# Kernel tuning notes

Measured on AMD Instinct MI355X. Metric: run time of the kernel, lower is better.

## Reference

```python
"""Two layers of a conditioned hybrid decoder trunk, run for a prompt group and a sample group
that share the same weights.

Each layer has two sub-layers:
  1. Parallel head-group mixer: chunked gMLP spatial gating | HGRN2 gated linear recurrence |
     Conformer convolution module. One combined input projection feeds all groups and one
     output projection reads their concatenated outputs.
  2. Squared-ReLU MLP.
Every sub-layer uses sandwich RMSNorm plus an adaLN shift/scale/gate computed from the
per-sequence conditioning vector:
  x <- x + gate * RMSNorm_post(f(RMSNorm_pre(x) * (1 + scale) + shift)).

Inputs:
  x_prompt   (BATCH, SEQ, D_MODEL)          positions 0..SEQ-1
  x_sample   (DEC_BATCH, DEC_SEQ, D_MODEL)  positions PAST_LEN..PAST_LEN+DEC_SEQ-1
  state_hgrn (DEPTH, DEC_BATCH, B_HEADS, B_KEY_DIM, B_VAL_DIM)  HGRN2 matrix state
  state_conv (DEPTH, DEC_BATCH, C_CONV - 1, C_WIDTH)  last GLU-output rows (conv input)
  c_prompt   (BATCH, D_MODEL), c_sample (DEC_BATCH, D_MODEL)  conditioning vectors
  weights stacked over a leading DEPTH axis.
Returns the tuple:
  y_prompt      (BATCH, SEQ, D_MODEL)
  y_sample      (DEC_BATCH, DEC_SEQ, D_MODEL)
  hgrn_prompt   (DEPTH, BATCH, B_HEADS, B_KEY_DIM, B_VAL_DIM)
  hgrn_sample   (DEPTH, DEC_BATCH, B_HEADS, B_KEY_DIM, B_VAL_DIM)
  conv_prompt   (DEPTH, BATCH, C_CONV - 1, C_WIDTH)
  conv_sample   (DEPTH, DEC_BATCH, C_CONV - 1, C_WIDTH)
  gmlp_v_sample (DEPTH, DEC_BATCH, DEC_SEQ, A_WIDTH)   v rows of the new 128-chunk
"""
import jax, jax.numpy as jnp
from jax import lax
import numpy as np

D_MODEL = 1024
BATCH = 8
SEQ = 2048
DEPTH = 2
DEC_BATCH = 128
DEC_SEQ = 4

D_MIX = D_MODEL
A_HEADS = 4
A_HEAD_DIM = D_MIX // 16
A_WIDTH = A_HEADS * A_HEAD_DIM
A_CHUNK = 128
B_HEADS = 8
B_KEY_DIM = D_MIX // 16
B_VAL_DIM = D_MIX // 16
B_KEY_WIDTH = B_HEADS * B_KEY_DIM
B_WIDTH = B_HEADS * B_VAL_DIM
B_CHUNK = 16
C_WIDTH = D_MIX // 4
C_CONV = 31
D_FF = 4 * D_MODEL
N_IN = 2 * A_WIDTH + 2 * B_KEY_WIDTH + 2 * B_WIDTH + 2 * C_WIDTH
EPS = 1e-6


def _rmsnorm(x, g):
    xf = x.astype(jnp.float32)
    y = xf * lax.rsqrt(jnp.mean(xf * xf, axis=-1, keepdims=True) + EPS)
    return (y * g.astype(jnp.float32)).astype(x.dtype)


def _layernorm(x, g, b):
    xf = x.astype(jnp.float32)
    xc = xf - jnp.mean(xf, axis=-1, keepdims=True)
    y = xc * lax.rsqrt(jnp.mean(xc * xc, axis=-1, keepdims=True) + EPS)
    return (y * g.astype(jnp.float32) + b.astype(jnp.float32)).astype(x.dtype)


def _chunk_gmlp(z, ln_g, ln_b, w_s, b_s):
    n, L, _ = z.shape
    z = jax.nn.gelu(z, approximate=False)
    u, v = jnp.split(z, 2, axis=-1)
    v = _layernorm(v, ln_g, ln_b)
    lc = min(L, A_CHUNK)
    nc = L // lc
    vh = v.reshape(n, nc, lc, A_HEADS, A_HEAD_DIM)
    mask = jnp.tril(jnp.ones((lc, lc), dtype=bool))
    w = jnp.where(mask, w_s[:, :lc, :lc], 0).astype(v.dtype)
    bias = b_s[:, :lc].T[None, None, :, :, None].astype(v.dtype)
    mixed = jnp.einsum('hts,ncshd->ncthd', w, vh) + bias
    return u * mixed.reshape(n, L, A_WIDTH), v


def _hgrn2(zq, zf, zi, zg, lb, gn_g, s0):
    f32 = jnp.float32
    n, L, _ = zq.shape
    q = (jax.nn.silu(zq.astype(f32)) * B_KEY_DIM ** -0.5).reshape(n, L, B_HEADS, B_KEY_DIM)
    f = lb.astype(f32) + (1.0 - lb.astype(f32)) * jax.nn.sigmoid(zf.astype(f32))
    logf = jnp.log(f).reshape(n, L, B_HEADS, B_KEY_DIM)
    k = (1.0 - f).reshape(n, L, B_HEADS, B_KEY_DIM)
    v = zi.astype(f32).reshape(n, L, B_HEADS, B_VAL_DIM)
    nchunk = -(-L // B_CHUNK)
    pad = nchunk * B_CHUNK - L

    def to_chunks(a):
        a = jnp.pad(a, ((0, 0), (0, pad), (0, 0), (0, 0)))
        return a.reshape(n, nchunk, B_CHUNK, B_HEADS, a.shape[-1]).transpose(1, 0, 3, 2, 4)

    mask = jnp.tril(jnp.ones((B_CHUNK, B_CHUNK), dtype=bool))

    def step(S, xs):
        qc, kc, vc, lfc = xs
        b = jnp.cumsum(lfc, axis=2)
        q_in = qc * jnp.exp(b)
        k_in = kc * jnp.exp(-b)
        scores = jnp.where(mask, jnp.einsum('nhtk,nhsk->nhts', q_in, k_in), 0.0)
        o = jnp.einsum('nhtk,nhkv->nhtv', q_in, S) + jnp.einsum('nhts,nhsv->nhtv', scores, vc)
        b_last = b[:, :, -1:, :]
        S = jnp.exp(b_last[:, :, 0, :, None]) * S + jnp.einsum('nhsk,nhsv->nhkv', kc * jnp.exp(b_last - b), vc)
        return S, o

    S, o = lax.scan(step, s0.astype(f32), (to_chunks(q), to_chunks(k), to_chunks(v), to_chunks(logf)))
    o = o.transpose(1, 0, 3, 2, 4).reshape(n, nchunk * B_CHUNK, B_HEADS, B_VAL_DIM)[:, :L]
    o = _rmsnorm(o, gn_g.reshape(B_HEADS, B_VAL_DIM)).reshape(n, L, B_WIDTH)
    o = o * jax.nn.silu(zg.astype(f32))
    return o.astype(zq.dtype), S


def _conformer_conv(z, buf, w_dw, b_dw, ln_g, ln_b):
    a, gate = jnp.split(z, 2, axis=-1)
    xg = a * jax.nn.sigmoid(gate)
    xx = jnp.concatenate([buf.astype(xg.dtype), xg], axis=1)
    y = lax.conv_general_dilated(
        xx, w_dw[:, None, :].astype(xg.dtype), window_strides=(1,), padding='VALID',
        dimension_numbers=('NWC', 'WIO', 'NWC'), feature_group_count=C_WIDTH)
    y = y + b_dw.astype(xg.dtype)
    y = jax.nn.silu(_layernorm(y, ln_g, ln_b))
    return y, xx[:, -(C_CONV - 1):]


def _trunk(x, c, s_hgrn, s_conv, lb_all, w_ada, b_ada, g_pre_mix, g_post_mix, g_pre_mlp, g_post_mlp,
           w_in, a_ln_g, a_ln_b, a_w_s, a_b_s, b_gn_g, c_w_dw, c_b_dw, c_ln_g, c_ln_b,
           w_out, w_up, w_down):
    sizes = [2 * A_WIDTH, B_KEY_WIDTH, B_KEY_WIDTH, B_WIDTH, B_WIDTH, 2 * C_WIDTH]
    split_at = [int(s) for s in np.cumsum(sizes)[:-1]]
    hg_out, cv_out, v_out = [], [], []
    for l in range(DEPTH):
        mod = jax.nn.silu(c) @ w_ada[l] + b_ada[l]
        sh1, sc1, gt1, sh2, sc2, gt2 = [m[:, None, :] for m in jnp.split(mod, 6, axis=-1)]
        h = _rmsnorm(x, g_pre_mix[l]) * (1.0 + sc1) + sh1
        z = h @ w_in[l]
        za, zq, zf, zi, zg, zc = jnp.split(z, split_at, axis=-1)
        ya, v_rows = _chunk_gmlp(za, a_ln_g[l], a_ln_b[l], a_w_s[l], a_b_s[l])
        yb, S = _hgrn2(zq, zf, zi, zg, lb_all[l], b_gn_g[l], s_hgrn[l])
        yc, buf = _conformer_conv(zc, s_conv[l], c_w_dw[l], c_b_dw[l], c_ln_g[l], c_ln_b[l])
        y = jnp.concatenate([ya, yb, yc], axis=-1) @ w_out[l]
        x = x + gt1 * _rmsnorm(y, g_post_mix[l])
        h = _rmsnorm(x, g_pre_mlp[l]) * (1.0 + sc2) + sh2
        y = jnp.square(jax.nn.relu(h @ w_up[l])) @ w_down[l]
        x = x + gt2 * _rmsnorm(y, g_post_mlp[l])
        hg_out.append(S.astype(s_hgrn.dtype))
        cv_out.append(buf.astype(s_conv.dtype))
        v_out.append(v_rows)
    return x, jnp.stack(hg_out), jnp.stack(cv_out), jnp.stack(v_out)


def setup_inputs(seed: int = 0) -> dict:
    key = jax.random.key(seed)
    ks = iter(jax.random.split(key, 32))
    nrm = lambda shape, s=1.0: jax.random.normal(next(ks), shape, jnp.float32) * s
    return {
        'x_prompt': nrm((BATCH, SEQ, D_MODEL)),
        'x_sample': nrm((DEC_BATCH, DEC_SEQ, D_MODEL)),
        'state_hgrn': nrm((DEPTH, DEC_BATCH, B_HEADS, B_KEY_DIM, B_VAL_DIM), 0.5),
        'state_conv': nrm((DEPTH, DEC_BATCH, C_CONV - 1, C_WIDTH), 0.5),
        'c_prompt': nrm((BATCH, D_MODEL)),
        'c_sample': nrm((DEC_BATCH, D_MODEL)),
        'w_ada': nrm((DEPTH, D_MODEL, 6 * D_MODEL), D_MODEL ** -0.5),
        'b_ada': nrm((DEPTH, 6 * D_MODEL), 0.01),
        'g_pre_mix': 1.0 + nrm((DEPTH, D_MODEL), 0.05),
        'g_post_mix': 1.0 + nrm((DEPTH, D_MODEL), 0.05),
        'g_pre_mlp': 1.0 + nrm((DEPTH, D_MODEL), 0.05),
        'g_post_mlp': 1.0 + nrm((DEPTH, D_MODEL), 0.05),
        'w_in': nrm((DEPTH, D_MODEL, N_IN), D_MODEL ** -0.5),
        'a_ln_g': 1.0 + nrm((DEPTH, A_WIDTH), 0.05),
        'a_ln_b': nrm((DEPTH, A_WIDTH), 0.02),
        'a_w_s': nrm((DEPTH, A_HEADS, A_CHUNK, A_CHUNK), A_CHUNK ** -0.5),
        'a_b_s': 1.0 + nrm((DEPTH, A_HEADS, A_CHUNK), 0.1),
        'b_lb': nrm((DEPTH, B_KEY_WIDTH), 1.0),
        'b_gn_g': 1.0 + nrm((DEPTH, B_WIDTH), 0.05),
        'c_w_dw': nrm((DEPTH, C_CONV, C_WIDTH), C_CONV ** -0.5),
        'c_b_dw': nrm((DEPTH, C_WIDTH), 0.02),
        'c_ln_g': 1.0 + nrm((DEPTH, C_WIDTH), 0.05),
        'c_ln_b': nrm((DEPTH, C_WIDTH), 0.02),
        'w_out': nrm((DEPTH, D_MIX, D_MODEL), D_MIX ** -0.5),
        'w_up': nrm((DEPTH, D_MODEL, D_FF), D_MODEL ** -0.5),
        'w_down': nrm((DEPTH, D_FF, D_MODEL), D_FF ** -0.5),
    }


def reference(x_prompt, x_sample, state_hgrn, state_conv, c_prompt, c_sample,
              w_ada, b_ada, g_pre_mix, g_post_mix, g_pre_mlp, g_post_mlp,
              w_in, a_ln_g, a_ln_b, a_w_s, a_b_s, b_lb, b_gn_g,
              c_w_dw, c_b_dw, c_ln_g, c_ln_b, w_out, w_up, w_down):
    lb_all = jnp.cumsum(jax.nn.softmax(b_lb.astype(jnp.float32), axis=0), axis=0)
    lb_all = lb_all - lb_all[0:1]
    weights = (w_ada, b_ada, g_pre_mix, g_post_mix, g_pre_mlp, g_post_mlp,
               w_in, a_ln_g, a_ln_b, a_w_s, a_b_s, b_gn_g, c_w_dw, c_b_dw, c_ln_g, c_ln_b,
               w_out, w_up, w_down)
    nb = x_prompt.shape[0]
    hg0 = jnp.zeros((DEPTH, nb, B_HEADS, B_KEY_DIM, B_VAL_DIM), x_prompt.dtype)
    cv0 = jnp.zeros((DEPTH, nb, C_CONV - 1, C_WIDTH), x_prompt.dtype)
    y_prompt, hgrn_prompt, conv_prompt, _ = _trunk(x_prompt, c_prompt, hg0, cv0, lb_all, *weights)
    y_sample, hgrn_sample, conv_sample, gmlp_v_sample = _trunk(
        x_sample, c_sample, state_hgrn, state_conv, lb_all, *weights)
    return (y_prompt, y_sample, hgrn_prompt, hgrn_sample, conv_prompt, conv_sample, gmlp_v_sample)
```

## Files before the change

### kernel.hip

```cpp
#include <hip/hip_runtime.h>
#include <hip/hip_cooperative_groups.h>
#include <cstdio>
#include <cstdint>
namespace cg = cooperative_groups;
namespace pg8 {
#define PG8_LAS __attribute__((address_space(3)))
typedef unsigned short bf16_t;
typedef short bf16x8 __attribute__((ext_vector_type(8)));
typedef float f32x4 __attribute__((ext_vector_type(4)));
typedef unsigned u32x4 __attribute__((ext_vector_type(4)));
constexpr int BM = 256, BK = 64, HALF = 128, HTB = HALF * BK * 2  , STAGE_BYTES = 8 * HTB, NXCD = 8, WGM = 8;

__host__ __device__ __forceinline__ int lds_byte(int r, int c) { const int st = (r >> 4) * 2 + (c >> 5), rr = r & 15, cc = c & 31, ob = rr * 64 + cc * 2; return st * 1024 + (ob ^ (((ob >> 9) & 1) << 5)); }
__host__ __device__ __forceinline__ void stage_rc(int b, int& R, int& C) { const int st = b / 1024, sb = b % 1024, swz = sb ^ (((sb >> 9) & 1) << 5); R = (st >> 1) * 16 + swz / 64; C = (st & 1) * 32 + (swz % 64) / 2; }
__host__ __device__ __forceinline__ int perm32(int rho) { const int n = rho >> 4, i = rho & 15; return 8 * (i >> 2) + 4 * n + (i & 3); }

struct Unit { int pm, pn; };
struct Gemm { const bf16_t* A; const bf16_t* Bt; int M, N, K; };

struct StaticOrder {
    int nM, nN, nwg, G, c;
    __host__ __device__ void init(int M, int N, int G_, int c_) { nM = M / BM; nN = N / BM; nwg = nM * nN; G = G_; c = c_; }
    __host__ __device__ bool next(int i, Unit& u) const {
        const long L = (long)i * G + c; if (L >= nwg) return false;
// ... 139 lines not shown
#undef PG8_SA
#undef PG8_SB
#undef PG8_STAGE
#undef PG8_LDA
#undef PG8_LDB
#undef PG8_MMA
#undef PG8_WAIT_V
#undef PG8_WAIT_L
#undef PG8_BAR
#undef PG8_SCHED
}
}

constexpr int DM = 1024, NB = 8, SEQ = 2048, NS = 128, DSEQ = 4, NIN = 3072, DFF = 4096;
constexpr int TP = NB * SEQ, TS = NS * DSEQ, T = TP + TS, NSEQ = NB + NS;
constexpr int Z_A = 0, Z_Q = 512, Z_F = 1024, Z_I = 1536, Z_G = 2048, Z_C = 2560;
constexpr int Y_A = 0, Y_B = 256, Y_C = 768;
constexpr int MODLD = 2 * 6 * DM;
constexpr float EPS = 1e-6f;
constexpr int HSEG = 128, NSEGS = SEQ / HSEG, HCH = HSEG / 16;
constexpr size_t O_Y = 0, O_HP = (size_t)T * DM, O_HS = O_HP + (size_t)2 * NB * 8 * 4096, O_CP = O_HS + (size_t)2 * NS * 8 * 4096,
                 O_CS = O_CP + (size_t)2 * NB * 30 * 256, O_GV = O_CS + (size_t)2 * NS * 30 * 256;
constexpr size_t MiB = 1u << 20;
constexpr size_t WS_AADA = 1 * MiB, WS_MOD = 2 * MiB, WS_WIN = 9 * MiB, WS_WOUT = 21 * MiB, WS_WUP = 25 * MiB, WS_WDN = 41 * MiB,
                 WS_HY = 57 * MiB, WS_Z = 90 * MiB, WS_YMIX = 189 * MiB, WS_U = 90 * MiB, WS_WADA = 90 * MiB, WS_SEGL = 222 * MiB, WS_SEGD = 238 * MiB, WS_END = 239 * MiB;
constexpr int LDS_BYTES = 147456, NWAVES = 8;

#define LAS __attribute__((address_space(3)))
typedef unsigned short bf16;
typedef float f32x4 __attribute__((ext_vector_type(4)));
typedef short s16x8 __attribute__((ext_vector_type(8)));
typedef short s16x4 __attribute__((ext_vector_type(4)));
typedef unsigned u32x2 __attribute__((ext_vector_type(2)));
typedef unsigned u32x4 __attribute__((ext_vector_type(4)));
#define LDS_FENCE() asm volatile("s_waitcnt lgkmcnt(0)" ::: "memory")

__device__ __forceinline__ float bf2f(unsigned b) { return __uint_as_float(b << 16); }
typedef float f32x2_t __attribute__((ext_vector_type(2))); typedef __bf16 bf16x2_t __attribute__((ext_vector_type(2)));
__device__ __forceinline__ unsigned pk2(float lo, float hi) { f32x2_t v = {lo, hi}; bf16x2_t b = __builtin_convertvector(v, bf16x2_t); return __builtin_bit_cast(unsigned, b); }
__device__ __forceinline__ unsigned f2bf(float f) { return pk2(f, 0.f) & 0xffffu; }
template <int CTRL> __device__ __forceinline__ float dpp_(float x) { return __builtin_bit_cast(float, __builtin_amdgcn_mov_dpp(__builtin_bit_cast(int, x), CTRL, 0xf, 0xf, true)); }
__device__ __forceinline__ float row16_sum(float v) {
    v += dpp_<0xB1>(v); v += dpp_<0x4E>(v); v += dpp_<0x141>(v); v += dpp_<0x128>(v); return v;
}
__device__ __forceinline__ float wave_sum(float v) {
    v = row16_sum(v);
    auto s = __builtin_amdgcn_permlane16_swap(__float_as_uint(v), __float_as_uint(v), false, false);
    v = __uint_as_float(s[0]) + __uint_as_float(s[1]);
    auto t = __builtin_amdgcn_permlane32_swap(__float_as_uint(v), __float_as_uint(v), false, false);
    return __uint_as_float(t[0]) + __uint_as_float(t[1]);
}
__device__ __forceinline__ float frcp(float x) { return __builtin_amdgcn_rcpf(x); }
__device__ __forceinline__ float sigmoidf_(float x) { return frcp(1.f + __expf(-x)); }
__device__ __forceinline__ float siluf_(float x) { return x * sigmoidf_(x); }
__device__ __forceinline__ float geluf_(float v) {
    const float t = frcp(fabsf(v) * 0.2316418882f + 1.0f);
    float q = t * 0.5307027145f + (-0.7265760135f); q = q * t + 0.7107068705f; q = q * t + (-0.142248368f); q = q * t + 0.127414796f; q = q * t;
    const float e = __builtin_amdgcn_exp2f(v * v * (-0.72134752044f));
    const float m = v * (q * e);
    return v < 0.f ? m : v - m;
}
__device__ __forceinline__ void unpack4(u32x2 r, float (&v)[4]) { v[0] = bf2f(r.x & 0xffffu); v[1] = bf2f(r.x >> 16); v[2] = bf2f(r.y & 0xffffu); v[3] = bf2f(r.y >> 16); }

struct Args { const float* in[26]; float* out; unsigned char* ws; };
enum { I_XP = 0, I_XS, I_SH, I_SC, I_CP, I_CS, I_WADA, I_BADA, I_GPRE1, I_GPOST1, I_GPRE2, I_GPOST2, I_WIN, I_ALNG, I_ALNB, I_AWS, I_ABS, I_BLB, I_BGN,
       I_CW, I_CB, I_CLNG, I_CLNB, I_WOUT, I_WUP, I_WDN };

__device__ __forceinline__ int seq_of_row(int r) { return r < TP ? (r >> 11) : NB + ((r - TP) >> 2); }

__device__ __forceinline__ void p0_transpose_item(const float* W, int K, int N, bf16* WT, int item, int lane) {
    const int nblk = N / 64, kb = item / nblk, nb = item % nblk, k0 = 64 * kb, n = 64 * nb + lane;
    const float* src = W + (size_t)k0 * N + n;
    float v[64];
#pragma unroll
    for (int i = 0; i < 64; ++i) v[i] = __builtin_nontemporal_load(src + (size_t)i * N);
    bf16* dst = WT + (size_t)n * K + k0;
#pragma unroll
    for (int g = 0; g < 8; ++g) { u32x4 o; o.x = pk2(v[8 * g], v[8 * g + 1]); o.y = pk2(v[8 * g + 2], v[8 * g + 3]); o.z = pk2(v[8 * g + 4], v[8 * g + 5]); o.w = pk2(v[8 * g + 6], v[8 * g + 7]);
        *(u32x4*)(dst + 8 * g) = o; }
}
constexpr int I_IN = 16 * 48, I_OUT = 16 * 16, I_UP = 16 * 64, I_DN = 64 * 16, I_ADA = 16 * 96;
constexpr int N_LATE0 = I_OUT + I_UP + I_DN, N_LATE1 = I_IN + I_OUT + I_UP + I_DN;
__device__ __forceinline__ void late_item(const Args& a, int lyr, int r, int lane) {
    unsigned char* ws = a.ws; const int l = lyr & 1;
    if (lyr == 2) { p0_transpose_item(a.in[I_WIN] + (size_t)DM * NIN, DM, NIN, (bf16*)(ws + WS_WIN) + (size_t)NIN * DM, r, lane); return; }
    if (r < I_OUT) { p0_transpose_item(a.in[I_WOUT] + (size_t)l * DM * DM, DM, DM, (bf16*)(ws + WS_WOUT) + (size_t)l * DM * DM, r, lane); return; } r -= I_OUT;
    if (r < I_UP) { p0_transpose_item(a.in[I_WUP] + (size_t)l * DM * DFF, DM, DFF, (bf16*)(ws + WS_WUP) + (size_t)l * DFF * DM, r, lane); return; } r -= I_UP;
    p0_transpose_item(a.in[I_WDN] + (size_t)l * DFF * DM, DFF, DM, (bf16*)(ws + WS_WDN) + (size_t)l * DM * DFF, r, lane);
}
__device__ __forceinline__ void p0_prologue(const Args& a, LAS unsigned char* lds, int gw, int NGW, int wave, int lane) {
    for (int it = gw; it < I_IN; it += NGW) p0_transpose_item(a.in[I_WIN], DM, NIN, (bf16*)(a.ws + WS_WIN), it, lane);
}

__device__ __forceinline__ const float* modp(const Args& a, int seq, int l, int part) { return (const float*)(a.ws + WS_MOD) + (size_t)seq * MODLD + (l * 6 + part) * DM; }
__device__ __forceinline__ void modulate_store(const f32x4 (&x)[4], const float* g, const float* sc, const float* sh, bf16* hrow, int lane) {
    float ss = 0.f;
#pragma unroll
    for (int j = 0; j < 4; ++j) ss += (x[j][0] * x[j][0] + x[j][1] * x[j][1]) + (x[j][2] * x[j][2] + x[j][3] * x[j][3]);
    const float rstd = rsqrtf(wave_sum(ss) * (1.f / DM) + EPS);
#pragma unroll
    for (int j = 0; j < 4; ++j) { const f32x4 gv = ((const f32x4*)g)[lane + 64 * j], sv = ((const f32x4*)sc)[lane + 64 * j], hv = ((const f32x4*)sh)[lane + 64 * j];
        const f32x4 h = x[j] * rstd * gv * (sv + 1.f) + hv; u32x2 w; w.x = pk2(h[0], h[1]); w.y = pk2(h[2], h[3]); ((u32x2*)hrow)[lane + 64 * j] = w; }
}
template <int MODE>
__device__ __forceinline__ void norm_rows(const float* xin, float* xout, bf16* hy, int nrows, const float* gate, const float* gpost, const float* gnext, const float* sc, const float* sh, int lane) {
    f32x4 cA[4], cB[4], cC[4];
#pragma unroll
    for (int j = 0; j < 4; ++j) {
        if (MODE != 0) cA[j] = ((const f32x4*)gate)[lane + 64 * j] * ((const f32x4*)gpost)[lane + 64 * j];
        if (MODE != 2) { cB[j] = ((const f32x4*)gnext)[lane + 64 * j] * (((const f32x4*)sc)[lane + 64 * j] + 1.f); cC[j] = ((const f32x4*)sh)[lane + 64 * j]; } }
    f32x4 x[4]; u32x2 yr[4];
#pragma unroll
    for (int j = 0; j < 4; ++j) { x[j] = __builtin_nontemporal_load((const f32x4*)xin + lane + 64 * j); if (MODE != 0) yr[j] = __builtin_nontemporal_load((const u32x2*)hy + lane + 64 * j); }
    for (int i = 0; i < nrows; ++i) {
        f32x4 nx[4]; u32x2 nyr[4];
        if (i + 1 < nrows) {
#pragma unroll
            for (int j = 0; j < 4; ++j) { nx[j] = __builtin_nontemporal_load((const f32x4*)(xin + (size_t)(i + 1) * DM) + lane + 64 * j); if (MODE != 0) nyr[j] = __builtin_nontemporal_load((const u32x2*)(hy + (size_t)(i + 1) * DM) + lane + 64 * j); } }
        if (MODE != 0) {
            f32x4 y[4]; float ss = 0.f;
#pragma unroll
            for (int j = 0; j < 4; ++j) { float t[4]; unpack4(yr[j], t); y[j] = (f32x4){t[0], t[1], t[2], t[3]}; ss += (t[0] * t[0] + t[1] * t[1]) + (t[2] * t[2] + t[3] * t[3]); }
            const float rstd = rsqrtf(wave_sum(ss) * (1.f / DM) + EPS);
#pragma unroll
            for (int j = 0; j < 4; ++j) { x[j] = x[j] + cA[j] * (y[j] * rstd); __builtin_nontemporal_store(x[j], (f32x4*)(xout + (size_t)i * DM) + lane + 64 * j); }
        }
        if (MODE != 2) {
            float ss = 0.f;
#pragma unroll
            for (int j = 0; j < 4; ++j) ss += (x[j][0] * x[j][0] + x[j][1] * x[j][1]) + (x[j][2] * x[j][2] + x[j][3] * x[j][3]);
            const float rstd = rsqrtf(wave_sum(ss) * (1.f / DM) + EPS);
#pragma unroll
            for (int j = 0; j < 4; ++j) { const f32x4 h = x[j] * rstd * cB[j] + cC[j]; u32x2 w; w.x = pk2(h[0], h[1]); w.y = pk2(h[2], h[3]); ((u32x2*)(hy + (size_t)i * DM))[lane + 64 * j] = w; }
        }
        if (i + 1 < nrows) {
#pragma unroll
            for (int j = 0; j < 4; ++j) { x[j] = nx[j]; if (MODE != 0) yr[j] = nyr[j]; } }
    }
}
__device__ __forceinline__ void prenorm0_phase(const Args& a, int gw, int NGW, int lane) {
    bf16* HY = (bf16*)(a.ws + WS_HY);
    for (int r0 = gw * 8; r0 < TP; r0 += NGW * 8) { const int s = r0 >> 11;
        norm_rows<0>(a.in[I_XP] + (size_t)r0 * DM, nullptr, HY + (size_t)r0 * DM, 8, nullptr, nullptr, a.in[I_GPRE1], modp(a, s, 0, 1), modp(a, s, 0, 0), lane); }
    for (int q = NGW - 1 - gw; q < TS; q += NGW) { const int s = NB + (q >> 2);
        norm_rows<0>(a.in[I_XS] + (size_t)q * DM, nullptr, HY + (size_t)(TP + q) * DM, 1, nullptr, nullptr, a.in[I_GPRE1], modp(a, s, 0, 1), modp(a, s, 0, 0), lane); }
}
template <int L, int WHICH>
__device__ __forceinline__ void postnorm_phase(const Args& a, int gw, int NGW, int lane) {
    constexpr int l = L, which = WHICH;
    bf16* HY = (bf16*)(a.ws + WS_HY);
    const float* gpost = a.in[which == 0 ? I_GPOST1 : I_GPOST2] + (size_t)l * DM;
    constexpr bool from_input = (l == 0 && which == 0);
    constexpr bool has_next = (which == 0) || (l + 1 < 2);
    constexpr int nl = which == 0 ? l : (l + 1 < 2 ? l + 1 : l);
    constexpr int MODE = has_next ? 1 : 2;
    const float* gnext = a.in[which == 0 ? I_GPRE2 : I_GPRE1] + (size_t)nl * DM;
    for (int r0 = gw * 8; r0 < TP; r0 += NGW * 8) { const int s = r0 >> 11;
        const float* xin = from_input ? a.in[I_XP] + (size_t)r0 * DM : a.out + (size_t)r0 * DM;
        norm_rows<MODE>(xin, a.out + (size_t)r0 * DM, HY + (size_t)r0 * DM, 8, modp(a, s, l, which == 0 ? 2 : 5), gpost, gnext, modp(a, s, nl, which == 0 ? 4 : 1), modp(a, s, nl, which == 0 ? 3 : 0), lane); }
    for (int q = NGW - 1 - gw; q < TS; q += NGW) { const int s = NB + (q >> 2); const int r = TP + q;
        const float* xin = from_input ? a.in[I_XS] + (size_t)q * DM : a.out + (size_t)r * DM;
        norm_rows<MODE>(xin, a.out + (size_t)r * DM, HY + (size_t)r * DM, 1, modp(a, s, l, which == 0 ? 2 : 5), gpost, gnext, modp(a, s, nl, which == 0 ? 4 : 1), modp(a, s, nl, which == 0 ? 3 : 0), lane); }
}

constexpr int VT_LD = 136;
template <int HALF> __device__ __forceinline__ void gmlp_chunk(const Args& a, int l, int chunk, LAS unsigned char* lds, int wave, int lane) {
    constexpr int NR = HALF ? 16 : 12, TT0 = HALF ? 6 : 0, TT1 = HALF ? 8 : 6;
    const bf16* Z = (const bf16*)(a.ws + WS_Z); bf16* Y = (bf16*)(a.ws + WS_YMIX);
    LAS bf16* vT = (LAS bf16*)lds;
    const int r0 = chunk * 128, fr = lane & 15, fq = lane >> 4;
    const f32x4 lg = ((const f32x4*)(a.in[I_ALNG] + l * 256))[lane], lb = ((const f32x4*)(a.in[I_ALNB] + l * 256))[lane];
    u32x2 rawv[NR];
#pragma unroll
    for (int i = 0; i < NR; ++i) rawv[i] = __builtin_nontemporal_load((const u32x2*)(Z + (size_t)(r0 + wave + 8 * i) * NIN + Z_A + 256 + 4 * lane));
#pragma unroll 4
    for (int i = 0; i < NR; ++i) { const int s = wave + 8 * i;
        float g[4]; unpack4(rawv[i], g);
#pragma unroll
        for (int e = 0; e < 4; ++e) g[e] = geluf_(g[e]);
        const float mean = wave_sum((g[0] + g[1]) + (g[2] + g[3])) * (1.f / 256.f);
#pragma unroll
        for (int e = 0; e < 4; ++e) g[e] -= mean;
        const float rstd = rsqrtf(wave_sum((g[0] * g[0] + g[1] * g[1]) + (g[2] * g[2] + g[3] * g[3])) * (1.f / 256.f) + EPS);
#pragma unroll
        for (int e = 0; e < 4; ++e) vT[(4 * lane + e) * VT_LD + s] = (bf16)f2bf(g[e] * rstd * lg[e] + lb[e]);
    }
    __syncthreads();
    const int h = wave >> 1, dtp = wave & 1;
    const float* W = a.in[I_AWS] + ((size_t)l * 4 + h) * 128 * 128; const float* bs = a.in[I_ABS] + (l * 4 + h) * 128;
#pragma unroll
    for (int tt = TT0; tt < TT1; ++tt) {
        f32x4 acc0 = {0.f, 0.f, 0.f, 0.f}, acc1 = {0.f, 0.f, 0.f, 0.f};
        const int t = 16 * tt + fr;
        constexpr int NK = 4;
        f32x4 w0[NK], w1[NK];
#pragma unroll
        for (int ks = 0; ks < NK; ++ks) if (ks <= (tt >> 1)) { const int s0 = 32 * ks + 8 * fq; w0[ks] = *(const f32x4*)(W + t * 128 + s0); w1[ks] = *(const f32x4*)(W + t * 128 + s0 + 4); }
        const float bias = bs[t];
        u32x2 rawu[2];
#pragma unroll
        for (int i = 0; i < 2; ++i) rawu[i] = __builtin_nontemporal_load((const u32x2*)(Z + (size_t)(r0 + t) * NIN + Z_A + h * 64 + (2 * dtp + i) * 16 + 4 * fq));
#pragma unroll
        for (int ks = 0; ks < NK; ++ks) if (ks <= (tt >> 1)) {
            const int s0 = 32 * ks + 8 * fq;
#pragma unroll
            for (int e = 0; e < 4; ++e) { if (s0 + e > t) w0[ks][e] = 0.f; if (s0 + 4 + e > t) w1[ks][e] = 0.f; }
            u32x4 bw; bw.x = pk2(w0[ks][0], w0[ks][1]); bw.y = pk2(w0[ks][2], w0[ks][3]); bw.z = pk2(w1[ks][0], w1[ks][1]); bw.w = pk2(w1[ks][2], w1[ks][3]);
            const s16x8 B = __builtin_bit_cast(s16x8, bw);
            const s16x8 A0 = *(const LAS s16x8*)(vT + (h * 64 + (2 * dtp) * 16 + fr) * VT_LD + s0);
            const s16x8 A1 = *(const LAS s16x8*)(vT + (h * 64 + (2 * dtp + 1) * 16 + fr) * VT_LD + s0);
            acc0 = __builtin_amdgcn_mfma_f32_16x16x32_bf16(A0, B, acc0, 0, 0, 0);
            acc1 = __builtin_amdgcn_mfma_f32_16x16x32_bf16(A1, B, acc1, 0, 0, 0);
        }
#pragma unroll
        for (int i = 0; i < 2; ++i) { const int col = h * 64 + (2 * dtp + i) * 16 + 4 * fq; const f32x4 m = i == 0 ? acc0 : acc1;
            float u[4]; unpack4(rawu[i], u);
            float o[4];
#pragma unroll
            for (int e = 0; e < 4; ++e) o[e] = geluf_(u[e]) * (m[e] + bias);
            u32x2 w; w.x = pk2(o[0], o[1]); w.y = pk2(o[2], o[3]); *(u32x2*)(Y + (size_t)(r0 + t) * DM + Y_A + col) = w; }
    }
    __syncthreads();
}
__device__ __forceinline__ void gmlp_sample(const Args& a, int l, int n, int lane) {
    const bf16* Z = (const bf16*)(a.ws + WS_Z); bf16* Y = (bf16*)(a.ws + WS_YMIX);
    const f32x4 lg = ((const f32x4*)(a.in[I_ALNG] + l * 256))[lane], lb = ((const f32x4*)(a.in[I_ALNB] + l * 256))[lane];
    const int h = lane >> 4; const float* W = a.in[I_AWS] + ((size_t)l * 4 + h) * 128 * 128; const float* bs = a.in[I_ABS] + (l * 4 + h) * 128;
    float v[4][4];
#pragma unroll
    for (int t = 0; t < 4; ++t) { const int r = TP + 4 * n + t;
        const u32x2 raw = *(const u32x2*)(Z + (size_t)r * NIN + Z_A + 256 + 4 * lane); float g[4]; unpack4(raw, g);
#pragma unroll
        for (int i = 0; i < 4; ++i) g[i] = geluf_(g[i]);
        const float mean = wave_sum((g[0] + g[1]) + (g[2] + g[3])) * (1.f / 256.f);
#pragma unroll
        for (int i = 0; i < 4; ++i) g[i] -= mean;
        const float rstd = rsqrtf(wave_sum((g[0] * g[0] + g[1] * g[1]) + (g[2] * g[2] + g[3] * g[3])) * (1.f / 256.f) + EPS);
#pragma unroll
        for (int i = 0; i < 4; ++i) v[t][i] = g[i] * rstd * lg[i] + lb[i];
        *(f32x4*)(a.out + O_GV + ((size_t)(l * NS + n) * 4 + t) * 256 + 4 * lane) = (f32x4){v[t][0], v[t][1], v[t][2], v[t][3]};
    }
#pragma unroll
    for (int t = 0; t < 4; ++t) { const int r = TP + 4 * n + t; const float bias = bs[t];
        const u32x2 raw = *(const u32x2*)(Z + (size_t)r * NIN + Z_A + 4 * lane); float u[4]; unpack4(raw, u); float o[4];
#pragma unroll
// ... 443 lines not shown
        __builtin_amdgcn_s_sleep(1);
        if ((++sp & 255u) == 0u) { if (xb_ld(&bar[XB_TMO])) break; if (sp > XB_SPIN_CAP) { atomicAdd(&bar[XB_TMO], 1u); break; } }
    }
    nloc = mine > 0u ? mine : 1u; nx = cnt > 0u ? cnt : 1u;
}

__device__ __forceinline__ void xcd_barrier(const XcdBarrier& b) {
    asm volatile("s_waitcnt vmcnt(0)" ::: "memory");
    __syncthreads();
    if (threadIdx.x == 0) {
        unsigned* bar = b.bar;
        __builtin_amdgcn_s_waitcnt(0);
        unsigned nloc = b.st[0], nx = b.st[1];
        if (nloc == 0u) { xcd_barrier_complete(bar, b.x, nloc, nx); b.st[0] = nloc; b.st[1] = nx; }
        const unsigned old = xb_add(&bar[XB_XSUB(b.x)], 1u);
        const unsigned gen = old / nloc;
        if (old + 1u == (gen + 1u) * nloc) {
            __builtin_amdgcn_fence(__ATOMIC_RELEASE, "agent");
            asm volatile("s_waitcnt vmcnt(0)" ::: "memory");
            const unsigned og = xb_add(&bar[XB_TOP], 1u);
            const unsigned tg = og / nx;
            if (og + 1u == (tg + 1u) * nx) xb_add(&bar[XB_TOPGEN], 1u);
            else XB_SPIN(xb_ld(&bar[XB_TOPGEN]) == tg, bar);
            __builtin_amdgcn_fence(__ATOMIC_ACQUIRE, "agent");
            xb_add(&bar[XB_XGEN(b.x)], 1u);
            asm volatile("s_waitcnt vmcnt(0)" ::: "memory");
        } else {
            XB_SPIN(xb_ld(&bar[XB_XGEN(b.x)]) == gen, bar);
            __builtin_amdgcn_fence(__ATOMIC_ACQUIRE, "agent");
            asm volatile("s_waitcnt vmcnt(0)" ::: "memory");
        }
    }
    __syncthreads();
}

constexpr int CW_BAR = 4096, LDS_MISC_OFF = 131072 + 64;
#define GSYNC() xcd_barrier(xbar)

__device__ __forceinline__ Args load_args() {
#if defined(__HIP_DEVICE_COMPILE__)
    const __attribute__((address_space(4))) void* p = (const __attribute__((address_space(4))) void*)__builtin_amdgcn_kernarg_segment_ptr(); asm volatile("" : "+s"(p));
    const __attribute__((address_space(4))) Args* q = (const __attribute__((address_space(4))) Args*)p;
    Args r;
#pragma unroll
    for (int i = 0; i < 26; ++i) r.in[i] = q->in[i];
    r.out = q->out; r.ws = q->ws; return r;
#else
    return Args{};
#endif
}
#define PH_IDS() int tid = threadIdx.x; asm volatile("" : "+v"(tid)); const int lane = tid & 63, wave = __builtin_amdgcn_readfirstlane(tid >> 6); \
    const int G = gridDim.x, bid = blockIdx.x, gw = bid * NWAVES + wave, NGW = G * NWAVES; const Args a = load_args(); unsigned char* ws = a.ws; \
    (void)lane; (void)wave; (void)gw; (void)NGW; (void)ws; (void)G; (void)bid;
template <int MODE> __device__ __forceinline__ void run_gemm(LAS unsigned char* lds, const void* A, const void* Bt, int M, int N, int K, void* O, int ldc, const float* bias, int rowlim) {
    pg8::Gemm g{(const pg8::bf16_t*)A, (const pg8::bf16_t*)Bt, M, N, K}; pg8::StaticOrder S; S.init(M, N, (int)gridDim.x, (int)blockIdx.x);
    pg8::EpiT<MODE> E{O, ldc, bias, rowlim};
    pg8::gemm_phase<pg8::EpiT<MODE>, pg8::StaticOrder, true, true>(lds, g, S, E);
}
template <int L> __device__ __forceinline__ void layer_body(LAS unsigned char* lds, const XcdBarrier& xbar) {
    constexpr int l = L;
    { PH_IDS(); run_gemm<0>(lds, ws + WS_HY, (const bf16*)(ws + WS_WIN) + (size_t)l * NIN * DM, TP, NIN, DM, ws + WS_Z, NIN, nullptr, 0); }
    { PH_IDS(); sgemm_phase<0, DM>(lds, (const bf16*)(ws + WS_HY) + (size_t)TP * DM, (const bf16*)(ws + WS_WIN) + (size_t)l * NIN * DM, NIN, (bf16*)(ws + WS_Z) + (size_t)TP * NIN, NIN, tid, wave, lane, bid, G); }
    GSYNC();
    {
        PH_IDS();
        constexpr int N_CONVP = NB * (SEQ / 64), N_CONVS = NS;
#ifndef NO_CONV
        for (int it = bid; it < N_CONVP + N_CONVS; it += G) {
            if (it < N_CONVP) conv_item(a, l, it / (SEQ / 64), (it % (SEQ / 64)) * 64, 64, lds, tid, wave, lane);
            else conv_item(a, l, NB + (it - N_CONVP), 0, 4, lds, tid, wave, lane);
        }
#endif
    }
    {   PH_IDS();
#ifndef NO_GMLP
        for (int it = G - 1 - bid; it < 2 * (TP / 128); it += G) { if (it & 1) gmlp_chunk<1>(a, l, it >> 1, lds, wave, lane); else gmlp_chunk<0>(a, l, it >> 1, lds, wave, lane); }
#endif
    }
    {   PH_IDS();
        LAS unsigned char* wl = lds + wave * 8192;
#ifndef NO_HGRN
        if (wave < 4) { for (int it = wave * G + bid; it < NB * 8 * NSEGS; it += 4 * G) hgrn_pass1(a, l, it, wl, lane); }
        else { for (int it = (wave - 4) * G + bid; it < NS * 8; it += 4 * G) hgrn_sample(a, l, it, wl, lane);
               for (int it = (wave - 4) * G + bid; it < N_LATE0; it += 4 * G) late_item(a, l, it, lane); }
#endif
    }
    {   PH_IDS();
#ifndef NO_GMLP
        for (int it = NGW - 1 - gw; it < NS; it += NGW) gmlp_sample(a, l, it, lane);
#endif
    }
    GSYNC();
    {
        PH_IDS();
        LAS unsigned char* wl = lds + wave * 8192;
#ifndef NO_HGRN
        for (int it = wave * G + bid; it < NB * 8 * NSEGS; it += NWAVES * G) hgrn_pass2(a, l, it, wl, lane);
        if (l == 0 && wave >= 4) for (int it = (wave - 4) * G + bid; it < I_IN; it += 4 * G) late_item(a, 2, it, lane);
#endif
    }
    GSYNC();
    { PH_IDS(); run_gemm<0>(lds, ws + WS_YMIX, (const bf16*)(ws + WS_WOUT) + (size_t)l * DM * DM, TP, DM, DM, ws + WS_HY, DM, nullptr, 0); }
    { PH_IDS(); sgemm_phase<0, DM, 16, 2>(lds, (const bf16*)(ws + WS_YMIX) + (size_t)TP * DM, (const bf16*)(ws + WS_WOUT) + (size_t)l * DM * DM, DM, (bf16*)(ws + WS_HY) + (size_t)TP * DM, DM, tid, wave, lane, G - 1 - bid, G); }
    GSYNC();
    { PH_IDS(); postnorm_phase<L, 0>(a, gw, NGW, lane); }
#ifndef SKIP_MLP
    GSYNC();
    { PH_IDS(); run_gemm<1>(lds, ws + WS_HY, (const bf16*)(ws + WS_WUP) + (size_t)l * DFF * DM, TP, DFF, DM, ws + WS_U, DFF, nullptr, 0); }
    { PH_IDS(); sgemm_phase<1, DM>(lds, (const bf16*)(ws + WS_HY) + (size_t)TP * DM, (const bf16*)(ws + WS_WUP) + (size_t)l * DFF * DM, DFF, (bf16*)(ws + WS_U) + (size_t)TP * DFF, DFF, tid, wave, lane, bid, G); }
    GSYNC();
    { PH_IDS(); run_gemm<0>(lds, ws + WS_U, (const bf16*)(ws + WS_WDN) + (size_t)l * DM * DFF, TP, DM, DFF, ws + WS_HY, DM, nullptr, 0); }
    { PH_IDS(); sgemm_phase<0, DFF, 16, 2>(lds, (const bf16*)(ws + WS_U) + (size_t)TP * DFF, (const bf16*)(ws + WS_WDN) + (size_t)l * DM * DFF, DM, (bf16*)(ws + WS_HY) + (size_t)TP * DM, DM, tid, wave, lane, G - 1 - bid, G); }
    GSYNC();
    { PH_IDS(); postnorm_phase<L, 1>(a, gw, NGW, lane); }
#endif
}
__global__ void __launch_bounds__(NWAVES * 64, 2) fwd_kernel(Args a_unused) {
    extern __shared__ __attribute__((aligned(16))) unsigned char lds_raw[];
    LAS unsigned char* lds = (LAS unsigned char*)lds_raw;
    cg::grid_group grid = cg::this_grid();
    XcdBarrier xbar;
    {   PH_IDS();
        if (tid < 16) ((LAS unsigned*)(lds + LDS_MISC_OFF))[tid] = 0u;
        __syncthreads();
        xbar = xcd_barrier_post((unsigned*)ws + CW_BAR, (volatile LAS unsigned*)(lds + LDS_MISC_OFF));
    }
    asm volatile("s_waitcnt vmcnt(0)" ::: "memory");
    grid.sync();
    { PH_IDS(); p0_prologue(a, lds, NGW - 1 - gw, NGW, wave, lane); }
    { PH_IDS(); ada_phase(lds, a, tid, wave, lane, bid, G); }
    GSYNC();
    { PH_IDS(); prenorm0_phase(a, gw, NGW, lane); }
    GSYNC();
    layer_body<0>(lds, xbar);
#ifndef ONLY_L0
    GSYNC();
    layer_body<1>(lds, xbar);
#endif
}

extern "C" void kernel_launch(void* const* d_in, const int* in_sizes, int n_in, void* d_out, int out_size, void* d_ws, size_t ws_size, hipStream_t stream) {
    static int grid = 0;
    if (grid == 0) {
        if (n_in != 26 || ws_size < WS_END) { fprintf(stderr, "kernel_launch: unexpected n_in %d / ws_size %zu\n", n_in, ws_size); grid = -1; return; }
        int dev = 0, cus = 0, per_cu = 0;
        (void)hipGetDevice(&dev); (void)hipDeviceGetAttribute(&cus, hipDeviceAttributeMultiprocessorCount, dev);
        (void)hipFuncSetAttribute((const void*)fwd_kernel, hipFuncAttributeMaxDynamicSharedMemorySize, LDS_BYTES);
        (void)hipOccupancyMaxActiveBlocksPerMultiprocessor(&per_cu, (const void*)fwd_kernel, NWAVES * 64, LDS_BYTES);
        if (per_cu < 1) { fprintf(stderr, "kernel_launch: occupancy query says %d blocks/CU\n", per_cu); per_cu = 1; }
        grid = cus;
        fprintf(stderr, "kernel_launch: grid %d (cus %d, per_cu %d), ws %zu\n", grid, cus, per_cu, ws_size);
    }
    if (grid < 0) return;
    (void)hipMemsetAsync(d_ws, 0, 65536, stream);
    Args a{};
    for (int i = 0; i < 26; ++i) a.in[i] = (const float*)d_in[i];
    a.out = (float*)d_out; a.ws = (unsigned char*)d_ws;
    void* args[] = {&a};
    hipError_t e = hipLaunchCooperativeKernel((const void*)fwd_kernel, dim3(grid), dim3(NWAVES * 64), args, LDS_BYTES, stream);
    if (e != hipSuccess) fprintf(stderr, "kernel_launch: cooperative launch failed: %s\n", hipGetErrorString(e));
}
```

Measured before the change: 1.288 ms.

## Move layer-1 weight transposes into layer-0 pass2 and deepen norm row prefetch

Layer-1 weight transposes (out, up, down projections) used to run inside layer 1's HGRN pass1 phase. They now run in layer 0's HGRN pass2 phase alongside the layer-1 input-projection transpose, so that work overlaps the layer-0 recurrence instead of adding to layer 1's critical path. The row normalisation helper also takes the row count as a template parameter, is fully unrolled, and prefetches two rows ahead using a 3-slot register ring. The deeper prefetch uses more registers, and pass2 in layer 0 now carries more transpose work.

```diff
diff --git a/kernel.hip b/kernel.hip
--- a/kernel.hip
+++ b/kernel.hip
@@ -245,8 +245,8 @@
 constexpr int I_IN = 16 * 48, I_OUT = 16 * 16, I_UP = 16 * 64, I_DN = 64 * 16, I_ADA = 16 * 96;
 constexpr int N_LATE0 = I_OUT + I_UP + I_DN, N_LATE1 = I_IN + I_OUT + I_UP + I_DN;
 __device__ __forceinline__ void late_item(const Args& a, int lyr, int r, int lane) {
-    unsigned char* ws = a.ws; const int l = lyr & 1;
-    if (lyr == 2) { p0_transpose_item(a.in[I_WIN] + (size_t)DM * NIN, DM, NIN, (bf16*)(ws + WS_WIN) + (size_t)NIN * DM, r, lane); return; }
+    unsigned char* ws = a.ws; const int l = lyr;
+    if (lyr == 1) { if (r < I_IN) { p0_transpose_item(a.in[I_WIN] + (size_t)l * DM * NIN, DM, NIN, (bf16*)(ws + WS_WIN) + (size_t)l * NIN * DM, r, lane); return; } r -= I_IN; }
     if (r < I_OUT) { p0_transpose_item(a.in[I_WOUT] + (size_t)l * DM * DM, DM, DM, (bf16*)(ws + WS_WOUT) + (size_t)l * DM * DM, r, lane); return; } r -= I_OUT;
     if (r < I_UP) { p0_transpose_item(a.in[I_WUP] + (size_t)l * DM * DFF, DM, DFF, (bf16*)(ws + WS_WUP) + (size_t)l * DFF * DM, r, lane); return; } r -= I_UP;
     p0_transpose_item(a.in[I_WDN] + (size_t)l * DFF * DM, DFF, DM, (bf16*)(ws + WS_WDN) + (size_t)l * DM * DFF, r, lane);
@@ -265,21 +265,22 @@
     for (int j = 0; j < 4; ++j) { const f32x4 gv = ((const f32x4*)g)[lane + 64 * j], sv = ((const f32x4*)sc)[lane + 64 * j], hv = ((const f32x4*)sh)[lane + 64 * j];
         const f32x4 h = x[j] * rstd * gv * (sv + 1.f) + hv; u32x2 w; w.x = pk2(h[0], h[1]); w.y = pk2(h[2], h[3]); ((u32x2*)hrow)[lane + 64 * j] = w; }
 }
-template <int MODE>
-__device__ __forceinline__ void norm_rows(const float* xin, float* xout, bf16* hy, int nrows, const float* gate, const float* gpost, const float* gnext, const float* sc, const float* sh, int lane) {
+template <int MODE, int NR>
+__device__ __forceinline__ void norm_rows(const float* xin, float* xout, bf16* hy, const float* gate, const float* gpost, const float* gnext, const float* sc, const float* sh, int lane) {
     f32x4 cA[4], cB[4], cC[4];
 #pragma unroll
     for (int j = 0; j < 4; ++j) {
         if (MODE != 0) cA[j] = ((const f32x4*)gate)[lane + 64 * j] * ((const f32x4*)gpost)[lane + 64 * j];
         if (MODE != 2) { cB[j] = ((const f32x4*)gnext)[lane + 64 * j] * (((const f32x4*)sc)[lane + 64 * j] + 1.f); cC[j] = ((const f32x4*)sh)[lane + 64 * j]; } }
-    f32x4 x[4]; u32x2 yr[4];
-#pragma unroll
-    for (int j = 0; j < 4; ++j) { x[j] = __builtin_nontemporal_load((const f32x4*)xin + lane + 64 * j); if (MODE != 0) yr[j] = __builtin_nontemporal_load((const u32x2*)hy + lane + 64 * j); }
-    for (int i = 0; i < nrows; ++i) {
-        f32x4 nx[4]; u32x2 nyr[4];
-        if (i + 1 < nrows) {
-#pragma unroll
-            for (int j = 0; j < 4; ++j) { nx[j] = __builtin_nontemporal_load((const f32x4*)(xin + (size_t)(i + 1) * DM) + lane + 64 * j); if (MODE != 0) nyr[j] = __builtin_nontemporal_load((const u32x2*)(hy + (size_t)(i + 1) * DM) + lane + 64 * j); } }
+    f32x4 xb[3][4]; u32x2 yb[3][4];
+#define NR_LOAD(slot, r) do { _Pragma("unroll") for (int j = 0; j < 4; ++j) { xb[slot][j] = __builtin_nontemporal_load((const f32x4*)(xin + (size_t)(r) * DM) + lane + 64 * j); \
+        if (MODE != 0) yb[slot][j] = __builtin_nontemporal_load((const u32x2*)(hy + (size_t)(r) * DM) + lane + 64 * j); } } while (0)
+    NR_LOAD(0, 0);
+    if (NR > 1) NR_LOAD(1, 1);
+#pragma unroll
+    for (int i = 0; i < NR; ++i) {
+        if (i + 2 < NR) NR_LOAD((i + 2) % 3, i + 2);
+        f32x4 (&x)[4] = xb[i % 3]; u32x2 (&yr)[4] = yb[i % 3];
         if (MODE != 0) {
             f32x4 y[4]; float ss = 0.f;
 #pragma unroll
@@ -296,17 +297,15 @@
 #pragma unroll
             for (int j = 0; j < 4; ++j) { const f32x4 h = x[j] * rstd * cB[j] + cC[j]; u32x2 w; w.x = pk2(h[0], h[1]); w.y = pk2(h[2], h[3]); ((u32x2*)(hy + (size_t)i * DM))[lane + 64 * j] = w; }
         }
-        if (i + 1 < nrows) {
-#pragma unroll
-            for (int j = 0; j < 4; ++j) { x[j] = nx[j]; if (MODE != 0) yr[j] = nyr[j]; } }
-    }
+    }
+#undef NR_LOAD
 }
 __device__ __forceinline__ void prenorm0_phase(const Args& a, int gw, int NGW, int lane) {
     bf16* HY = (bf16*)(a.ws + WS_HY);
     for (int r0 = gw * 8; r0 < TP; r0 += NGW * 8) { const int s = r0 >> 11;
-        norm_rows<0>(a.in[I_XP] + (size_t)r0 * DM, nullptr, HY + (size_t)r0 * DM, 8, nullptr, nullptr, a.in[I_GPRE1], modp(a, s, 0, 1), modp(a, s, 0, 0), lane); }
+        norm_rows<0, 8>(a.in[I_XP] + (size_t)r0 * DM, nullptr, HY + (size_t)r0 * DM, nullptr, nullptr, a.in[I_GPRE1], modp(a, s, 0, 1), modp(a, s, 0, 0), lane); }
     for (int q = NGW - 1 - gw; q < TS; q += NGW) { const int s = NB + (q >> 2);
-        norm_rows<0>(a.in[I_XS] + (size_t)q * DM, nullptr, HY + (size_t)(TP + q) * DM, 1, nullptr, nullptr, a.in[I_GPRE1], modp(a, s, 0, 1), modp(a, s, 0, 0), lane); }
+        norm_rows<0, 1>(a.in[I_XS] + (size_t)q * DM, nullptr, HY + (size_t)(TP + q) * DM, nullptr, nullptr, a.in[I_GPRE1], modp(a, s, 0, 1), modp(a, s, 0, 0), lane); }
 }
 template <int L, int WHICH>
 __device__ __forceinline__ void postnorm_phase(const Args& a, int gw, int NGW, int lane) {
@@ -320,10 +319,10 @@
     const float* gnext = a.in[which == 0 ? I_GPRE2 : I_GPRE1] + (size_t)nl * DM;
     for (int r0 = gw * 8; r0 < TP; r0 += NGW * 8) { const int s = r0 >> 11;
         const float* xin = from_input ? a.in[I_XP] + (size_t)r0 * DM : a.out + (size_t)r0 * DM;
-        norm_rows<MODE>(xin, a.out + (size_t)r0 * DM, HY + (size_t)r0 * DM, 8, modp(a, s, l, which == 0 ? 2 : 5), gpost, gnext, modp(a, s, nl, which == 0 ? 4 : 1), modp(a, s, nl, which == 0 ? 3 : 0), lane); }
+        norm_rows<MODE, 8>(xin, a.out + (size_t)r0 * DM, HY + (size_t)r0 * DM, modp(a, s, l, which == 0 ? 2 : 5), gpost, gnext, modp(a, s, nl, which == 0 ? 4 : 1), modp(a, s, nl, which == 0 ? 3 : 0), lane); }
     for (int q = NGW - 1 - gw; q < TS; q += NGW) { const int s = NB + (q >> 2); const int r = TP + q;
         const float* xin = from_input ? a.in[I_XS] + (size_t)q * DM : a.out + (size_t)r * DM;
-        norm_rows<MODE>(xin, a.out + (size_t)r * DM, HY + (size_t)r * DM, 1, modp(a, s, l, which == 0 ? 2 : 5), gpost, gnext, modp(a, s, nl, which == 0 ? 4 : 1), modp(a, s, nl, which == 0 ? 3 : 0), lane); }
+        norm_rows<MODE, 1>(xin, a.out + (size_t)r * DM, HY + (size_t)r * DM, modp(a, s, l, which == 0 ? 2 : 5), gpost, gnext, modp(a, s, nl, which == 0 ? 4 : 1), modp(a, s, nl, which == 0 ? 3 : 0), lane); }
 }
 
 constexpr int VT_LD = 136;
@@ -933,7 +932,7 @@
 #ifndef NO_HGRN
         if (wave < 4) { for (int it = wave * G + bid; it < NB * 8 * NSEGS; it += 4 * G) hgrn_pass1(a, l, it, wl, lane); }
         else { for (int it = (wave - 4) * G + bid; it < NS * 8; it += 4 * G) hgrn_sample(a, l, it, wl, lane);
-               for (int it = (wave - 4) * G + bid; it < N_LATE0; it += 4 * G) late_item(a, l, it, lane); }
+               if (l == 0) for (int it = (wave - 4) * G + bid; it < N_LATE0; it += 4 * G) late_item(a, 0, it, lane); }
 #endif
     }
     {   PH_IDS();
@@ -947,7 +946,7 @@
         LAS unsigned char* wl = lds + wave * 8192;
 #ifndef NO_HGRN
         for (int it = wave * G + bid; it < NB * 8 * NSEGS; it += NWAVES * G) hgrn_pass2(a, l, it, wl, lane);
-        if (l == 0 && wave >= 4) for (int it = (wave - 4) * G + bid; it < I_IN; it += 4 * G) late_item(a, 2, it, lane);
+        if (l == 0 && wave >= 4) for (int it = (wave - 4) * G + bid; it < N_LATE1; it += 4 * G) late_item(a, 1, it, lane);
 #endif
     }
     GSYNC();
```

New measurement: 1.283 ms. No clear change (-0.4%).
